# Optimization experiments

Measured on AMD Instinct MI355X. Metric: run time of the kernel, lower is better.

## Reference

```python
"""Hybrid conditioned decoder layer: macaron half-step SwiGLU FFNs around a parallel
GLA + FoX token-mixing block, with sandwich RMSNorm and adaLN conditioning.

Inputs:  x (BATCH, SEQ, D_MODEL) float32, c (BATCH, D_MODEL) float32, per-layer
         parameters stacked along a leading DEPTH axis.
Output:  (BATCH, SEQ, D_MODEL).

Per layer (residual stream x, conditioning c):
  mods = Linear(SiLU(c)) -> (shift, scale, gate) for each of 3 sub-layers
  x += 1/2 * gate1 * PostNorm1(SwiGLU1(PreNorm1(x)*(1+scale1)+shift1))
  h  = PreNorm2(x)*(1+scale2)+shift2
  z  = h @ W_in  (columns: GLA q,k,v,low-rank gate,out-gate | FoX q,k,v,forget | merge gates)
  o_A = GLA(chunked, gated low-rank decay) ; o_B = FoX(softmax + cumulative log-forget bias)
  y  = (sigmoid(gA)*(o_A@P_A) + sigmoid(gB)*(o_B@P_B)) @ W_out
  x += gate2 * PostNorm2(y)
  x += 1/2 * gate3 * PostNorm3(SwiGLU2(PreNorm3(x)*(1+scale3)+shift3))
"""
import jax, jax.numpy as jnp
from jax import lax
import numpy as np

D_MODEL = 1024
BATCH = 2
SEQ = 8192
DEPTH = 1

EPS = 1e-6
D_FF = 2816
N_MOD = 9
GLA_HEADS = 4
GLA_DK = D_MODEL // 2
GLA_DV = D_MODEL
GLA_HK = GLA_DK // GLA_HEADS
GLA_HV = GLA_DV // GLA_HEADS
GLA_RANK = 16
GLA_TAU = 16.0
GLA_CHUNK = 64
FOX_HEADS = 16
FOX_HD = D_MODEL // FOX_HEADS
FOX_W = FOX_HEADS * FOX_HD
Q_BLOCK = 128
SPLITS = (GLA_DK, GLA_DK, GLA_DV, GLA_RANK, GLA_DV, FOX_W, FOX_W, FOX_W, FOX_HEADS, D_MODEL, D_MODEL)
IN_COLS = 2 * GLA_DK + 2 * GLA_DV + GLA_RANK + 3 * FOX_W + FOX_HEADS + 2 * D_MODEL


def rmsnorm(x, g):
    xf = x.astype(jnp.float32)
    y = xf * lax.rsqrt(jnp.mean(xf * xf, axis=-1, keepdims=True) + EPS)
    return (y * g.astype(jnp.float32)).astype(x.dtype)


def swiglu(h, w_gu, w_dn):
    g, u = jnp.split(h @ w_gu, 2, axis=-1)
    return (jax.nn.silu(g) * u) @ w_dn


def gla_chunked(q, k, v, log_a):
    """Causal gated linear attention. q,k,log_a: (B,H,T,dk); v: (B,H,T,dv), float32.
    S_t = diag(alpha_t) S_{t-1} + k_t v_t^T ; o_t = q_t S_t."""
    B, H, T, dk = q.shape
    dv = v.shape[-1]
    C = GLA_CHUNK
    N = T // C

    def to_chunks(a):
        return a.reshape(B, H, N, C, a.shape[-1]).transpose(2, 0, 1, 3, 4)

    qc, kc, vc, gc = to_chunks(q), to_chunks(k), to_chunks(v), to_chunks(log_a)
    causal = jnp.tril(jnp.ones((C, C), dtype=bool))[:, :, None]

    def step(S, inp):
        qi, ki, vi, gi = inp
        b = jnp.cumsum(gi, axis=2)
        o_inter = jnp.einsum('bhtd,bhde->bhte', qi * jnp.exp(b), S)
        diff = b[:, :, :, None, :] - b[:, :, None, :, :]
        decay = jnp.exp(jnp.where(causal, diff, -jnp.inf))
        A = jnp.einsum('bhtd,bhsd,bhtsd->bhts', qi, ki, decay)
        o = o_inter + jnp.einsum('bhts,bhse->bhte', A, vi)
        b_last = b[:, :, -1:, :]
        S_new = jnp.exp(b_last[:, :, 0, :, None]) * S + jnp.einsum(
            'bhsd,bhse->bhde', ki * jnp.exp(b_last - b), vi)
        return S_new, o

    S0 = jnp.zeros((B, H, dk, dv), jnp.float32)
    _, o = lax.scan(step, S0, (qc, kc, vc, gc))
    return o.transpose(1, 2, 0, 3, 4).reshape(B, H, T, dv)


def fox_attention(q, k, v, logf):
    """Forgetting attention. q,k,v: (B,H,T,hd); logf: (B,H,T) float32 log forget gates.
    logit[t,s] = q_t.k_s/sqrt(hd) + F_t - F_s, F = cumsum(log f), causal softmax."""
    B, H, T, hd = q.shape
    F = jnp.cumsum(logf, axis=-1)
    nb = T // Q_BLOCK
    qb = q.reshape(B, H, nb, Q_BLOCK, hd).transpose(2, 0, 1, 3, 4)
    Fb = F.reshape(B, H, nb, Q_BLOCK).transpose(2, 0, 1, 3)
    kpos = jnp.arange(T)
    scale = hd ** -0.5

    def block(args):
        qi, Fi, i = args
        s = jnp.einsum('bhqd,bhkd->bhqk', qi, k).astype(jnp.float32) * scale
        s = s + Fi[..., None] - F[:, :, None, :]
        qpos = i * Q_BLOCK + jnp.arange(Q_BLOCK)
        s = jnp.where(kpos[None, :] <= qpos[:, None], s, -jnp.inf)
        p = jax.nn.softmax(s, axis=-1)
        return jnp.einsum('bhqk,bhkd->bhqd', p.astype(v.dtype), v)

    o = lax.map(block, (qb, Fb, jnp.arange(nb)))
    return o.transpose(1, 2, 0, 3, 4).reshape(B, H, T, hd)


def token_mixer(h, w_in, w_a2, b_a, b_f, g_gla, w_pa, w_pb, w_out):
    B, T, _ = h.shape
    f32 = jnp.float32
    z = h @ w_in
    cuts = np.cumsum(SPLITS)[:-1].tolist()
    q_a, k_a, v_a, a_low, r_a, q_b, k_b, v_b, f_b, gate_a, gate_b = jnp.split(z, cuts, axis=-1)

    def heads(t, n):
        return t.reshape(B, T, n, -1).transpose(0, 2, 1, 3)

    log_a = jax.nn.log_sigmoid((a_low @ w_a2 + b_a).astype(f32)) / GLA_TAU
    o_a = gla_chunked(heads(q_a.astype(f32) * (GLA_HK ** -0.5), GLA_HEADS),
                      heads(k_a.astype(f32), GLA_HEADS),
                      heads(v_a.astype(f32), GLA_HEADS),
                      heads(log_a, GLA_HEADS))
    o_a = rmsnorm(o_a.transpose(0, 2, 1, 3), g_gla.reshape(GLA_HEADS, GLA_HV))
    o_a = o_a.astype(h.dtype).reshape(B, T, GLA_DV) * jax.nn.silu(r_a)

    logf = jax.nn.log_sigmoid((f_b + b_f).astype(f32)).transpose(0, 2, 1)
    o_b = fox_attention(heads(q_b, FOX_HEADS), heads(k_b, FOX_HEADS), heads(v_b, FOX_HEADS), logf)
    o_b = o_b.transpose(0, 2, 1, 3).reshape(B, T, FOX_W)

    merged = jax.nn.sigmoid(gate_a) * (o_a @ w_pa) + jax.nn.sigmoid(gate_b) * (o_b @ w_pb)
    return merged @ w_out


def setup_inputs(seed: int = 0) -> dict:
    key = jax.random.key(seed)
    ks = jax.random.split(key, 20)
    L, D = DEPTH, D_MODEL
    nrm = jax.random.normal

    def w(k, shape, fan_in):
        return nrm(k, shape, jnp.float32) * fan_in ** -0.5

    return {
        "x": nrm(ks[0], (BATCH, SEQ, D), jnp.float32),
        "c": nrm(ks[1], (BATCH, D), jnp.float32),
        "w_ada": w(ks[2], (L, D, N_MOD * D), D) * 0.5,
        "b_ada": 0.02 * nrm(ks[3], (L, N_MOD * D), jnp.float32),
        "g_pre": 1.0 + 0.05 * nrm(ks[4], (L, 3, D), jnp.float32),
        "g_post": 1.0 + 0.05 * nrm(ks[5], (L, 3, D), jnp.float32),
        "w_gu1": w(ks[6], (L, D, 2 * D_FF), D),
        "w_dn1": w(ks[7], (L, D_FF, D), D_FF),
        "w_gu2": w(ks[8], (L, D, 2 * D_FF), D),
        "w_dn2": w(ks[9], (L, D_FF, D), D_FF),
        "w_in": w(ks[10], (L, D, IN_COLS), D),
        "w_a2": w(ks[11], (L, GLA_RANK, GLA_DK), GLA_RANK),
        "b_a": 0.1 * nrm(ks[12], (L, GLA_DK), jnp.float32),
        "b_f": 1.0 + 0.1 * nrm(ks[13], (L, FOX_HEADS), jnp.float32),
        "g_gla": 1.0 + 0.05 * nrm(ks[14], (L, GLA_DV), jnp.float32),
        "w_pa": w(ks[15], (L, GLA_DV, D), GLA_DV),
        "w_pb": w(ks[16], (L, FOX_W, D), FOX_W),
        "w_out": w(ks[17], (L, D, D), D),
    }


def reference(x, c, w_ada, b_ada, g_pre, g_post, w_gu1, w_dn1, w_gu2, w_dn2,
              w_in, w_a2, b_a, b_f, g_gla, w_pa, w_pb, w_out):
    B = x.shape[0]
    for l in range(DEPTH):
        mods = (jax.nn.silu(c) @ w_ada[l] + b_ada[l]).reshape(B, N_MOD, 1, D_MODEL)
        sh1, sc1, gt1, sh2, sc2, gt2, sh3, sc3, gt3 = [mods[:, i] for i in range(N_MOD)]

        h = rmsnorm(x, g_pre[l, 0]) * (1 + sc1) + sh1
        x = x + 0.5 * gt1 * rmsnorm(swiglu(h, w_gu1[l], w_dn1[l]), g_post[l, 0])

        h = rmsnorm(x, g_pre[l, 1]) * (1 + sc2) + sh2
        y = token_mixer(h, w_in[l], w_a2[l], b_a[l], b_f[l], g_gla[l], w_pa[l], w_pb[l], w_out[l])
        x = x + gt2 * rmsnorm(y, g_post[l, 1])

        h = rmsnorm(x, g_pre[l, 2]) * (1 + sc3) + sh3
        x = x + 0.5 * gt3 * rmsnorm(swiglu(h, w_gu2[l], w_dn2[l]), g_post[l, 2])
    return x
```

## Files before the change

kernel.hip:

```cpp
#include <hip/hip_runtime.h>
#include <hip/hip_cooperative_groups.h>
#include <cstdio>
#include <cstdint>
namespace cg = cooperative_groups;

#define DEVI __device__ __forceinline__
typedef unsigned short bf16_t;
typedef float f32x4 __attribute__((ext_vector_type(4)));
typedef unsigned u32x4 __attribute__((ext_vector_type(4)));
typedef unsigned u32x2 __attribute__((ext_vector_type(2)));

constexpr int BATCH = 2, T = 8192, D = 1024, M = BATCH * T, DFF = 2816, NMODS = 9 * D, INC = 8224;
constexpr float EPS = 1e-6f, LOG2E = 1.4426950408889634f;
constexpr float C2 = 0.125f * LOG2E;
constexpr float QA_SCALE = 0.08838834764831845f;

constexpr size_t MiB = 1u << 20;
constexpr size_t WS_CTL = 0;
constexpr size_t WS_WIN1 = 1 * MiB;
constexpr size_t WS_WIN2 = 11 * MiB;
constexpr size_t WS_WPA = 17 * MiB, WS_WPB = 19 * MiB, WS_WOUT = 21 * MiB;
constexpr size_t WS_MODS = 23 * MiB;
constexpr size_t WS_MODP = 23 * MiB + 128 * 1024;
constexpr size_t WS_DEC = 23 * MiB + 768 * 1024;
// ... 2 lines not shown
constexpr size_t WS_ALOW = 24 * MiB;
constexpr size_t WS_LOGF = 25 * MiB;
constexpr size_t WS_FCUM = 26 * MiB;
constexpr size_t WS_XN = 27 * MiB;
constexpr size_t WS_QA = 59 * MiB, WS_KA = 75 * MiB, WS_VA = 91 * MiB, WS_QB = 123 * MiB, WS_KB = 155 * MiB, WS_VB = 187 * MiB;
constexpr size_t WS_RA = 59 * MiB, WS_GA = 155 * MiB, WS_GB = 187 * MiB;
constexpr size_t WS_H = 59 * MiB;
constexpr size_t WS_Y = 147 * MiB;
constexpr size_t WS_Y2 = 59 * MiB;
constexpr size_t WS_WGU = 219 * MiB;
constexpr size_t WS_WDN = 230 * MiB;
constexpr size_t WS_U = 219 * MiB;
constexpr int LDS_BYTES = 147456, MISC_OFF = 147392;
#ifndef GLA_MFMA
#define GLA_MFMA 1
#endif

struct Params { const float* in[18]; float* out; unsigned char* ws; };
enum { I_X = 0, I_C, I_WADA, I_BADA, I_GPRE, I_GPOST, I_WGU1, I_WDN1, I_WGU2, I_WDN2, I_WIN, I_WA2, I_BA, I_BF, I_GGLA, I_WPA, I_WPB, I_WOUT };

DEVI float bf2f(bf16_t v) { return __uint_as_float((unsigned)v << 16); }
DEVI unsigned f2bf(float f) { unsigned u = __float_as_uint(f); return (u + 0x7fffu + ((u >> 16) & 1u)) >> 16; }
DEVI unsigned pk2(float lo, float hi) { return f2bf(lo) | (f2bf(hi) << 16); }
DEVI float wave_sum(float v) {
#pragma unroll
    for (int o = 1; o < 64; o <<= 1) v += __shfl_xor(v, o);
    return v;
}
DEVI float sigmoid_f(float x) { return 1.f / (1.f + __expf(-x)); }
DEVI float silu_f(float x) { return x / (1.f + __expf(-x)); }
DEVI float logsigmoid_f(float x) { return fminf(x, 0.f) - log1pf(__expf(-fabsf(x))); }
DEVI void unpack8(const u32x4 v, float* f) {
    f[0] = __uint_as_float(v.x << 16); f[1] = __uint_as_float(v.x & 0xffff0000u);
    f[2] = __uint_as_float(v.y << 16); f[3] = __uint_as_float(v.y & 0xffff0000u);
    f[4] = __uint_as_float(v.z << 16); f[5] = __uint_as_float(v.z & 0xffff0000u);
    f[6] = __uint_as_float(v.w << 16); f[7] = __uint_as_float(v.w & 0xffff0000u);
}

DEVI void transpose_item(const float* W, int K, int N, int k0, int srcn0, bf16_t* WT, int dstrow0, float* scr, int lane) {
#pragma unroll 8
    for (int i = 0; i < 32; ++i) { const int kk = 2 * i + (lane >> 5); scr[kk * 33 + (lane & 31)] = W[(size_t)(k0 + kk) * N + srcn0 + (lane & 31)]; }
    __builtin_amdgcn_s_waitcnt(0); __builtin_amdgcn_wave_barrier();
    const int c = lane & 7;
#pragma unroll
    for (int j = 0; j < 4; ++j) { const int n = (lane >> 3) + 8 * j; const float* s = scr + (8 * c) * 33 + n;
        u32x4 o; o.x = pk2(s[0 * 33], s[1 * 33]); o.y = pk2(s[2 * 33], s[3 * 33]); o.z = pk2(s[4 * 33], s[5 * 33]); o.w = pk2(s[6 * 33], s[7 * 33]);
        *(u32x4*)(WT + (size_t)(dstrow0 + n) * K + k0 + 8 * c) = o; }
    __builtin_amdgcn_s_waitcnt(0); __builtin_amdgcn_wave_barrier();
}
DEVI int src_win1(int r) { return r < 2048 ? r : r + 1040; }
DEVI int src_win2(int r) { return r < 1024 ? r + 2064 : r + 5152; }
DEVI int src_gu(int r) { const int t = r >> 8, w = r & 255; return w < 128 ? 128 * t + w : DFF + 128 * t + (w - 128); }

DEVI void convert_ffn_weights(const Params& p, unsigned char* lds, const float* wgu, const float* wdn) {
    const int lane = threadIdx.x & 63, wave = threadIdx.x >> 6;
    float* scr = (float*)(lds + wave * 16384);
    const int gw = blockIdx.x * 8 + wave, NGW = gridDim.x * 8;
    bf16_t* WGU = (bf16_t*)(p.ws + WS_WGU); bf16_t* WDN = (bf16_t*)(p.ws + WS_WDN);
    constexpr int I_GU = 16 * 176, I_DN = 44 * 32;
    for (int it = gw; it < I_GU + I_DN; it += NGW) {
        if (it < I_GU) { const int kb = it / 176, nb = it % 176; transpose_item(wgu, D, 2 * DFF, 64 * kb, src_gu(32 * nb), WGU, 32 * nb, scr, lane); }
        else { const int r = it - I_GU, kb = r / 32, nb = r % 32; transpose_item(wdn, DFF, D, 64 * kb, 32 * nb, WDN, 32 * nb, scr, lane); }
    }
}

DEVI void ph_prologue(const Params& p, unsigned char* lds) {
    const int tid = threadIdx.x, lane = tid & 63, wave = tid >> 6;
    float* sc = (float*)lds;
    for (int v = tid; v < 2 * D; v += 512) sc[v] = silu_f(p.in[I_C][v]);
    __syncthreads();
    {
        const int g = blockIdx.x * 512 + tid;
        if (g < 8 * NMODS) {
            const int ks = g / NMODS, j = g % NMODS; const float* w = p.in[I_WADA] + (size_t)(ks * 128) * NMODS + j;
            float s0 = 0.f, s1 = 0.f;
#pragma unroll 8
            for (int i = 0; i < 128; ++i) { const float wv = w[(size_t)i * NMODS]; s0 += sc[ks * 128 + i] * wv; s1 += sc[D + ks * 128 + i] * wv; }
            float* mp = (float*)(p.ws + WS_MODP);
            mp[(ks * 2 + 0) * NMODS + j] = s0; mp[(ks * 2 + 1) * NMODS + j] = s1;
        }
    }
    __syncthreads();
    for (int v = blockIdx.x * 512 + tid; v < 32 * 128 + 32 * 32; v += gridDim.x * 512) ((unsigned*)(p.ws + WS_KMAX))[v] = 0u;
    float* scr = (float*)(lds + wave * 16384);
    const int gw = blockIdx.x * 8 + wave, NGW = gridDim.x * 8;
    constexpr int I_W1 = 16 * 160, I_W2 = 16 * 96, I_P = 16 * 32;
    const float* win = p.in[I_WIN];
    for (int it = gw; it < I_W1 + I_W2 + 3 * I_P; it += NGW) {
        int r = it;
        if (r < I_W1) { const int kb = r / 160, nb = r % 160; transpose_item(win, D, INC, 64 * kb, src_win1(32 * nb), (bf16_t*)(p.ws + WS_WIN1), 32 * nb, scr, lane); continue; } r -= I_W1;
        if (r < I_W2) { const int kb = r / 96, nb = r % 96; transpose_item(win, D, INC, 64 * kb, src_win2(32 * nb), (bf16_t*)(p.ws + WS_WIN2), 32 * nb, scr, lane); continue; } r -= I_W2;
        const int w = r / I_P, q = r % I_P, kb = q / 32, nb = q % 32;
        const float* src = p.in[w == 0 ? I_WPA : (w == 1 ? I_WPB : I_WOUT)]; bf16_t* dst = (bf16_t*)(p.ws + (w == 0 ? WS_WPA : (w == 1 ? WS_WPB : WS_WOUT)));
        transpose_item(src, D, D, 64 * kb, 32 * nb, dst, 32 * nb, scr, lane);
    }
    convert_ffn_weights(p, lds, p.in[I_WGU1], p.in[I_WDN1]);
}

DEVI void ph_mods_xn1(const Params& p, unsigned char* lds) {
    const int tid = threadIdx.x, lane = tid & 63, wave = tid >> 6;
    const float* mp = (const float*)(p.ws + WS_MODP); float* mods = (float*)(p.ws + WS_MODS); const float* bada = p.in[I_BADA];
    for (int v = blockIdx.x * 512 + tid; v < 2 * NMODS; v += gridDim.x * 512) { const int b = v / NMODS, j = v % NMODS; float s = bada[j];
#pragma unroll
        for (int ks = 0; ks < 8; ++ks) s += mp[(ks * 2 + b) * NMODS + j];
        mods[v] = s; }
    float* lm = (float*)lds;
    for (int v = tid; v < 4096; v += 512) { const int b = v >> 11, j = v & 2047; float s = bada[j];
#pragma unroll
        for (int ks = 0; ks < 8; ++ks) s += mp[(ks * 2 + b) * NMODS + j];
        lm[v] = s; }
    __syncthreads();
    const int gw = blockIdx.x * 8 + wave, NGW = gridDim.x * 8;
    const float* gpre = p.in[I_GPRE]; bf16_t* XN = (bf16_t*)(p.ws + WS_XN);
    for (int m = gw; m < M; m += NGW) {
        const int b = m >> 13; const f32x4* xr = (const f32x4*)(p.in[I_X] + (size_t)m * D) + lane;
        f32x4 v[4]; float ss = 0.f;
#pragma unroll
        for (int j = 0; j < 4; ++j) { v[j] = xr[64 * j]; ss += (v[j].x * v[j].x + v[j].y * v[j].y) + (v[j].z * v[j].z + v[j].w * v[j].w); }
        const float rstd = rsqrtf(wave_sum(ss) * (1.f / D) + EPS);
        u32x2* o8 = (u32x2*)(XN + (size_t)m * D) + lane;
#pragma unroll
        for (int j = 0; j < 4; ++j) { const int col = 4 * lane + 256 * j; const f32x4 g = *(const f32x4*)(gpre + col);
            const f32x4 sh = *(const f32x4*)(lm + b * 2048 + col), s1 = *(const f32x4*)(lm + b * 2048 + 1024 + col);
            const f32x4 h = v[j] * rstd * g * (1.f + s1) + sh; u32x2 w; w.x = pk2(h.x, h.y); w.y = pk2(h.z, h.w); o8[64 * j] = w; }
    }
}

DEVI void ph_norm_res(const Params& p, const float* Y, const float* xin, float* xout, bool mk_xn, int sub  , float gs) {
    const int tid = threadIdx.x, lane = tid & 63, wave = tid >> 6;
    const int gw = blockIdx.x * 8 + wave, NGW = gridDim.x * 8;
    const float* mods = (const float*)(p.ws + WS_MODS); const float* gpost = p.in[I_GPOST] + sub * D; const float* gpre = p.in[I_GPRE] + (sub + 1) * D;
    bf16_t* XN = (bf16_t*)(p.ws + WS_XN);
    for (int m = gw; m < M; m += NGW) {
        const int b = m >> 13; const float* mb = mods + b * NMODS;
        const f32x4* yr = (const f32x4*)(Y + (size_t)m * D) + lane; const f32x4* xr = (const f32x4*)(xin + (size_t)m * D) + lane; f32x4* xo = (f32x4*)(xout + (size_t)m * D) + lane;
        f32x4 y[4]; float ss = 0.f;
#pragma unroll
        for (int j = 0; j < 4; ++j) { y[j] = yr[64 * j]; ss += (y[j].x * y[j].x + y[j].y * y[j].y) + (y[j].z * y[j].z + y[j].w * y[j].w); }
        const float rstd = rsqrtf(wave_sum(ss) * (1.f / D) + EPS); float s2 = 0.f;
#pragma unroll
        for (int j = 0; j < 4; ++j) { const int col = 4 * lane + 256 * j; const f32x4 g = *(const f32x4*)(gpost + col), gt = *(const f32x4*)(mb + (3 * sub + 2) * D + col);
            const f32x4 xn = xr[64 * j] + gs * gt * (y[j] * rstd * g); xo[64 * j] = xn; y[j] = xn; s2 += (xn.x * xn.x + xn.y * xn.y) + (xn.z * xn.z + xn.w * xn.w); }
        if (mk_xn) {
            const float r2 = rsqrtf(wave_sum(s2) * (1.f / D) + EPS); u32x2* o8 = (u32x2*)(XN + (size_t)m * D) + lane;
#pragma unroll
            for (int j = 0; j < 4; ++j) { const int col = 4 * lane + 256 * j; const f32x4 g = *(const f32x4*)(gpre + col);
                const f32x4 sh = *(const f32x4*)(mb + (3 * sub + 3) * D + col), s1 = *(const f32x4*)(mb + (3 * sub + 4) * D + col);
                const f32x4 h = y[j] * r2 * g * (1.f + s1) + sh; u32x2 w; w.x = pk2(h.x, h.y); w.y = pk2(h.z, h.w); o8[64 * j] = w; }
        }
    }
}

template <bool DUAL, class Epi>
DEVI void gemm_simple(unsigned char* lds, const bf16_t* A, const bf16_t* Bt, int Mrows, int Nlog, int K, const Epi& E) {
    float* As = (float*)lds; float* Bs = As + 32 * 132;
    const int tid = threadIdx.x, ty = tid >> 4, tx = tid & 15;
    const int LC = DUAL ? 64 : 128, ntn = Nlog / LC, ntiles = (Mrows / 128) * ntn;
    for (int tile = blockIdx.x; tile < ntiles; tile += gridDim.x) {
        const int tm = tile / ntn, tn = tile % ntn;
        float acc[4][8];
#pragma unroll
        for (int i = 0; i < 4; ++i)
#pragma unroll
            for (int j = 0; j < 8; ++j) acc[i][j] = 0.f;
        const int lr = tid >> 2, kc = (tid & 3) * 8;
        const int brow = DUAL ? ((tn >> 1) * 256 + (lr >= 64 ? 128 : 0) + (tn & 1) * 64 + (lr & 63)) : tn * 128 + lr;
// ... 68 lines not shown
        for (int w = 0; w < wave; ++w) run += wt[w];
#pragma unroll
        for (int i = 0; i < 4; ++i) { f32x4 o; run += (double)v[i].x; o.x = (float)run; run += (double)v[i].y; o.y = (float)run; run += (double)v[i].z; o.z = (float)run; run += (double)v[i].w; o.w = (float)run; ((f32x4*)fc)[i] = o; }
    }
    __syncthreads();
}
DEVI void ph_qk_norms(const Params& p) {
    const int lane = threadIdx.x & 63, gw = blockIdx.x * 8 + (threadIdx.x >> 6), NGW = gridDim.x * 8;
    const bf16_t* QB = (const bf16_t*)(p.ws + WS_QB); const bf16_t* KB = (const bf16_t*)(p.ws + WS_KB);
    unsigned* kmax = (unsigned*)(p.ws + WS_KMAX); unsigned* qmax = (unsigned*)(p.ws + WS_QMAX);
    for (int g = gw; g < M / 8; g += NGW) {
        float qm = 0.f, km = 0.f;
        for (int r = 0; r < 8; ++r) { const size_t off = (size_t)(g * 8 + r) * D + 16 * lane; float f[16];
            unpack8(*(const u32x4*)(QB + off), f); unpack8(*(const u32x4*)(QB + off + 8), f + 8); float sq = 0.f;
#pragma unroll
            for (int i = 0; i < 16; ++i) sq += f[i] * f[i];
            unpack8(*(const u32x4*)(KB + off), f); unpack8(*(const u32x4*)(KB + off + 8), f + 8); float sk = 0.f;
#pragma unroll
            for (int i = 0; i < 16; ++i) sk += f[i] * f[i];
            sq += __shfl_xor(sq, 1); sq += __shfl_xor(sq, 2); sk += __shfl_xor(sk, 1); sk += __shfl_xor(sk, 2);
            qm = fmaxf(qm, sq); km = fmaxf(km, sk); }
        if ((lane & 3) == 0) { const int row0 = g * 8, b = row0 >> 13, t = row0 & (T - 1), bh = b * 16 + (lane >> 2);
            atomicMax(kmax + bh * 128 + (t >> 6), __float_as_uint(km)); atomicMax(qmax + bh * 32 + (t >> 8), __float_as_uint(qm)); }
    }
}

template <bool OUT>
DEVI void gla_rec(const Params& p, unsigned char* lds, int unit) {
    const int j = unit & 31, bh = unit >> 5, h = bh & 3, b = bh >> 2;
    const int tid = threadIdx.x, e = tid & 255, dh = tid >> 8, d0 = dh * 64;
    float* qs = (float*)lds; float* ks = qs + 2048; float* al = ks + 2048; float* vs = al + 2048; float* red = vs + 4096; float* lsum = red + 8192;
    float* U = (float*)(p.ws + WS_U) + (size_t)unit * 32768;
    const bf16_t* QA = (const bf16_t*)(p.ws + WS_QA); const bf16_t* KA = (const bf16_t*)(p.ws + WS_KA); bf16_t* VA = (bf16_t*)(p.ws + WS_VA);
    const float* alow = (const float*)(p.ws + WS_ALOW);
    float S[64];
#pragma unroll
    for (int i = 0; i < 64; ++i) S[i] = OUT ? U[(d0 + i) * 256 + e] : 0.f;
    const int dd = tid & 127, tq = tid >> 7;
    float wa[16];
#pragma unroll
    for (int r = 0; r < 16; ++r) wa[r] = p.in[I_WA2][r * 512 + h * 128 + dd];
    const float ba = p.in[I_BA][h * 128 + dd];
    float lacc = 0.f;
    for (int sb = 0; sb < 16; ++sb) {
        const int t0 = b * T + j * 256 + sb * 16;
#pragma unroll
        for (int r = 0; r < 4; ++r) { const int tt = tq + 4 * r; const size_t row = (size_t)(t0 + tt);
            const f32x4* ar = (const f32x4*)(alow + row * 16); float s = ba;
#pragma unroll
            for (int q4 = 0; q4 < 4; ++q4) { const f32x4 a = ar[q4]; s += a.x * wa[4 * q4] + a.y * wa[4 * q4 + 1] + a.z * wa[4 * q4 + 2] + a.w * wa[4 * q4 + 3]; }
            const float la = logsigmoid_f(s) * (1.f / 16.f); lacc += la; al[tt * 128 + dd] = __expf(la);
            qs[tt * 128 + dd] = bf2f(QA[row * 512 + h * 128 + dd]); ks[tt * 128 + dd] = bf2f(KA[row * 512 + h * 128 + dd]); }
#pragma unroll
        for (int r = 0; r < 8; ++r) { const int idx = tid + 512 * r, tt = idx >> 8, ee = idx & 255; vs[idx] = bf2f(VA[(size_t)(t0 + tt) * D + h * 256 + ee]); }
        __syncthreads();
        for (int tt = 0; tt < 16; ++tt) {
            const float v = vs[tt * 256 + e]; float acc = 0.f;
            const float* alp = al + tt * 128 + d0; const float* kp = ks + tt * 128 + d0; const float* qp = qs + tt * 128 + d0;
#pragma unroll
            for (int i = 0; i < 64; ++i) { S[i] = alp[i] * S[i] + kp[i] * v; if (OUT) acc += qp[i] * S[i]; }
            if (OUT) red[(tt * 2 + dh) * 256 + e] = acc;
        }
        __syncthreads();
        if (OUT) {
#pragma unroll
            for (int r = 0; r < 8; ++r) { const int idx = tid + 512 * r, tt = idx >> 8, ee = idx & 255;
                VA[(size_t)(t0 + tt) * D + h * 256 + ee] = (bf16_t)f2bf(red[(tt * 2) * 256 + ee] + red[(tt * 2 + 1) * 256 + ee]); }
        }
    }
    if (!OUT) {
#pragma unroll
        for (int i = 0; i < 64; ++i) U[(d0 + i) * 256 + e] = S[i];
        lsum[tq * 128 + dd] = lacc; __syncthreads();
        if (tid < 128) ((float*)(p.ws + WS_DEC))[unit * 128 + tid] = __expf(lsum[tid] + lsum[128 + tid] + lsum[256 + tid] + lsum[384 + tid]);
    }
    __syncthreads();
}

#define LAS3 __attribute__((address_space(3)))
typedef short v4i16_t __attribute__((ext_vector_type(4)));
typedef short bf16x8_t __attribute__((ext_vector_type(8)));
typedef float f32x16_t __attribute__((ext_vector_type(16)));
constexpr size_t WS_E127 = 23 * MiB + 640 * 1024;
DEVI bf16x8_t tr_pair(const LAS3 char* p0, const LAS3 char* p1) {
    const v4i16_t a = __builtin_amdgcn_ds_read_tr16_b64_v4i16((LAS3 v4i16_t*)p0), b = __builtin_amdgcn_ds_read_tr16_b64_v4i16((LAS3 v4i16_t*)p1);
    return (bf16x8_t){a[0], a[1], a[2], a[3], b[0], b[1], b[2], b[3]};
}
DEVI int crow16(int r, int hi) { return (r & 3) + 8 * (r >> 2) + 4 * hi; }
DEVI float exp_cl(float x) { return __expf(fminf(x, 80.f)); }

DEVI void gla_passA(const Params& p, unsigned char* ldsg, int unit) {
    constexpr int KEP = 320, VP = 576, LV = 256 * KEP, LX = LV + 64 * VP;
    const int j = unit & 31, bh = unit >> 5, h = bh & 3, b = bh >> 2;
    int tid_ = threadIdx.x; asm volatile("" : "+v"(tid_));
    const int tid = tid_, lane = tid & 63, wave = __builtin_amdgcn_readfirstlane(tid >> 6), hi = lane >> 5;
    LAS3 char* lds = (LAS3 char*)ldsg; LAS3 float* tot = (LAS3 float*)(lds + LX); LAS3 float* scl = tot + 512;
    const size_t row0 = (size_t)b * T + j * 256;
    bf16_t* QA = (bf16_t*)(p.ws + WS_QA); bf16_t* KA = (bf16_t*)(p.ws + WS_KA); const bf16_t* VA = (const bf16_t*)(p.ws + WS_VA);
    const float* alow = (const float*)(p.ws + WS_ALOW);
    {
        const int dd = tid & 127, tq = tid >> 7;
        float wa[16];
#pragma unroll
        for (int r = 0; r < 16; ++r) wa[r] = p.in[I_WA2][r * 512 + h * 128 + dd];
        const float ba = p.in[I_BA][h * 128 + dd];
        float la[64]; float cum = 0.f;
#pragma unroll
        for (int i = 0; i < 64; ++i) { const f32x4* ar = (const f32x4*)(alow + (row0 + 64 * tq + i) * 16); float s = ba;
#pragma unroll
            for (int q4 = 0; q4 < 4; ++q4) { const f32x4 a = ar[q4]; s += a.x * wa[4 * q4] + a.y * wa[4 * q4 + 1] + a.z * wa[4 * q4 + 2] + a.w * wa[4 * q4 + 3]; }
            cum += logsigmoid_f(s) * (1.f / 16.f); la[i] = cum; }
        tot[tq * 128 + dd] = cum;
        __syncthreads();
        const float t0 = tot[dd], t1 = tot[128 + dd], t2 = tot[256 + dd], t3 = tot[384 + dd];
        const float off = tq == 0 ? 0.f : (tq == 1 ? t0 : (tq == 2 ? t0 + t1 : t0 + t1 + t2)), b127 = t0 + t1, b255 = b127 + t2 + t3;
#pragma unroll
        for (int i = 0; i < 64; ++i) { const float bt = off + la[i]; const size_t g = (row0 + 64 * tq + i) * 512 + h * 128 + dd;
            const unsigned qe = f2bf(bf2f(QA[g]) * exp_cl(bt - b127)), ke = f2bf(bf2f(KA[g]) * exp_cl(b127 - bt));
            QA[g] = (bf16_t)qe; KA[g] = (bf16_t)ke; *(LAS3 bf16_t*)(lds + (64 * tq + i) * KEP + dd * 2) = (bf16_t)ke; }
        if (tq == 0) { ((float*)(p.ws + WS_E127))[unit * 128 + dd] = __expf(b127); ((float*)(p.ws + WS_DEC))[unit * 128 + dd] = __expf(b255); scl[dd] = __expf(b255 - b127); }
    }
    const int db = wave & 3, eb0 = 4 * (wave >> 2), q4l = (lane & 15) >> 2, pl = lane & 3, chl = (lane >> 4) & 1;
    f32x16_t acc[4];
#pragma unroll
    for (int i = 0; i < 4; ++i) acc[i] = f32x16_t{};
    for (int R = 0; R < 4; ++R) {
        __syncthreads();
#pragma unroll
        for (int i = 0; i < 4; ++i) { const int c = tid + 512 * i, row = c >> 5, ch = c & 31;
            *(LAS3 u32x4*)(lds + LV + row * VP + ch * 16) = *(const u32x4*)(VA + (row0 + 64 * R + row) * D + h * 256 + 8 * ch); }
        __syncthreads();
#pragma unroll
        for (int g = 0; g < 4; ++g) {
            const LAS3 char* ka = lds + (64 * R + 16 * g + 8 * hi + q4l) * KEP + (32 * db + 16 * chl + 4 * pl) * 2;
            const bf16x8_t A = tr_pair(ka, ka + 4 * KEP);
            const LAS3 char* va = lds + LV + (16 * g + 8 * hi + q4l) * VP + (16 * chl + 4 * pl) * 2;
#pragma unroll
            for (int e4 = 0; e4 < 4; ++e4) { const bf16x8_t B = tr_pair(va + (eb0 + e4) * 64, va + (eb0 + e4) * 64 + 4 * VP);
                acc[e4] = __builtin_amdgcn_mfma_f32_32x32x16_bf16(A, B, acc[e4], 0, 0, 0); }
        }
    }
    float* U = (float*)(p.ws + WS_U) + (size_t)unit * 32768;
#pragma unroll
    for (int e4 = 0; e4 < 4; ++e4)
#pragma unroll
        for (int r = 0; r < 16; ++r) { const int d = 32 * db + crow16(r, hi); U[d * 256 + 32 * (eb0 + e4) + (lane & 31)] = scl[d] * acc[e4][r]; }
    __syncthreads();
}

DEVI void gla_passC(const Params& p, unsigned char* ldsg, int unit) {
    constexpr int SP = 272, VP = 576, KEO = 128 * VP, KEP = 272;
    const int j = unit & 31, bh = unit >> 5, h = bh & 3, b = bh >> 2;
    int tid_ = threadIdx.x; asm volatile("" : "+v"(tid_));
    const int tid = tid_, lane = tid & 63, wave = __builtin_amdgcn_readfirstlane(tid >> 6), hi = lane >> 5, l31 = lane & 31;
    LAS3 char* lds = (LAS3 char*)ldsg;
    const size_t row0 = (size_t)b * T + j * 256;
    const bf16_t* QA = (const bf16_t*)(p.ws + WS_QA); const bf16_t* KA = (const bf16_t*)(p.ws + WS_KA); bf16_t* VA = (bf16_t*)(p.ws + WS_VA);
#pragma unroll
    for (int i = 0; i < 8; ++i) { const int c = tid + 512 * i, row = c >> 4, ch = c & 15;
        *(LAS3 u32x4*)(lds + KEO + row * KEP + ch * 16) = *(const u32x4*)(KA + (row0 + row) * 512 + h * 128 + 8 * ch); }
    { const float* S = (const float*)(p.ws + WS_U) + (size_t)unit * 32768; const float* e127 = (const float*)(p.ws + WS_E127) + unit * 128;
#pragma unroll
      for (int i = 0; i < 8; ++i) { const int it = tid + 512 * i, e = it & 255, d0 = (it >> 8) * 8; float v[8];
#pragma unroll
          for (int q = 0; q < 8; ++q) v[q] = S[(d0 + q) * 256 + e] * e127[d0 + q];
          u32x4 w; w.x = pk2(v[0], v[1]); w.y = pk2(v[2], v[3]); w.z = pk2(v[4], v[5]); w.w = pk2(v[6], v[7]);
          *(LAS3 u32x4*)(lds + e * SP + d0 * 2) = w; } }
    const int tb = wave < 4 ? wave : 11 - wave;
    bf16x8_t qf[8];
#pragma unroll
    for (int g = 0; g < 8; ++g) qf[g] = *(const bf16x8_t*)(QA + (row0 + 32 * tb + l31) * 512 + h * 128 + 16 * g + 8 * hi);
    f32x16_t o[8];
#pragma unroll
    for (int i = 0; i < 8; ++i) o[i] = f32x16_t{};
    __syncthreads();
#pragma unroll
    for (int eb = 0; eb < 8; ++eb)
#pragma unroll
        for (int g = 0; g < 8; ++g) { const bf16x8_t B = *(const LAS3 bf16x8_t*)(lds + (32 * eb + l31) * SP + (16 * g + 8 * hi) * 2);
            o[eb] = __builtin_amdgcn_mfma_f32_32x32x16_bf16(qf[g], B, o[eb], 0, 0, 0); }
    const int q4l = (lane & 15) >> 2, pl = lane & 3, chl = (lane >> 4) & 1;
    for (int R = 0; R < 2; ++R) {
        __syncthreads();
#pragma unroll
        for (int i = 0; i < 8; ++i) { const int c = tid + 512 * i, row = c >> 5, ch = c & 31;
            *(LAS3 u32x4*)(lds + row * VP + ch * 16) = *(const u32x4*)(VA + (row0 + 128 * R + row) * D + h * 256 + 8 * ch); }
        __syncthreads();
        if (tb >= 4 * R) {
            const int sbe = tb < 4 * R + 3 ? tb : 4 * R + 3;
            for (int sb = 4 * R; sb <= sbe; ++sb) {
                f32x16_t st = f32x16_t{};
#pragma unroll
                for (int g = 0; g < 8; ++g) { const bf16x8_t A = *(const LAS3 bf16x8_t*)(lds + KEO + (32 * sb + l31) * KEP + (16 * g + 8 * hi) * 2);
                    st = __builtin_amdgcn_mfma_f32_32x32x16_bf16(A, qf[g], st, 0, 0, 0); }
                if (sb == tb) {
#pragma unroll
                    for (int r = 0; r < 16; ++r) if (crow16(r, hi) > l31) st[r] = 0.f;
                }
                u32x4 w0, w1;
                w0.x = pk2(st[0], st[1]); w0.y = pk2(st[2], st[3]); w0.z = pk2(st[4], st[5]); w0.w = pk2(st[6], st[7]);
                w1.x = pk2(st[8], st[9]); w1.y = pk2(st[10], st[11]); w1.z = pk2(st[12], st[13]); w1.w = pk2(st[14], st[15]);
                const bf16x8_t pa0 = __builtin_bit_cast(bf16x8_t, w0), pa1 = __builtin_bit_cast(bf16x8_t, w1);
                const LAS3 char* vb = lds + ((32 * sb - 128 * R) + 4 * hi + q4l) * VP + (16 * chl + 4 * pl) * 2;
#pragma unroll
                for (int eb = 0; eb < 8; ++eb) {
                    const bf16x8_t B0 = tr_pair(vb + eb * 64, vb + eb * 64 + 8 * VP), B1 = tr_pair(vb + eb * 64 + 16 * VP, vb + eb * 64 + 24 * VP);
                    o[eb] = __builtin_amdgcn_mfma_f32_32x32x16_bf16(pa0, B0, o[eb], 0, 0, 0);
                    o[eb] = __builtin_amdgcn_mfma_f32_32x32x16_bf16(pa1, B1, o[eb], 0, 0, 0); }
            }
        }
    }
    __syncthreads();
    const float* gg = p.in[I_GGLA] + h * 256;
    float gv[8];
#pragma unroll
    for (int eb = 0; eb < 8; ++eb) gv[eb] = gg[32 * eb + l31];
#pragma unroll
    for (int r = 0; r < 16; ++r) { float ss = 0.f;
#pragma unroll
        for (int eb = 0; eb < 8; ++eb) ss += o[eb][r] * o[eb][r];
        ss += __shfl_xor(ss, 1); ss += __shfl_xor(ss, 2); ss += __shfl_xor(ss, 4); ss += __shfl_xor(ss, 8); ss += __shfl_xor(ss, 16);
        const float rstd = rsqrtf(ss * (1.f / 256.f) + EPS); bf16_t* op = VA + (row0 + 32 * tb + crow16(r, hi)) * D + h * 256 + l31;
#pragma unroll
        for (int eb = 0; eb < 8; ++eb) op[32 * eb] = (bf16_t)f2bf(o[eb][r] * rstd * gv[eb]); }
    __syncthreads();
}
DEVI void ph_gla_scan(const Params& p) {
    float* U = (float*)(p.ws + WS_U); const float* dec = (const float*)(p.ws + WS_DEC);
    for (int v = blockIdx.x * 512 + threadIdx.x; v < 8 * 32768; v += gridDim.x * 512) {
        const int bh = v >> 15, de = v & 32767, d = de >> 8; float s = 0.f;
        for (int j = 0; j < 32; ++j) { const int unit = bh * 32 + j; float* q = U + (size_t)unit * 32768 + de; const float u = *q; *q = s; s = dec[unit * 128 + d] * s + u; }
    }
}
DEVI void ph_oa_norm(const Params& p) {
    const int lane = threadIdx.x & 63, gw = blockIdx.x * 8 + (threadIdx.x >> 6), NGW = gridDim.x * 8;
    bf16_t* OA = (bf16_t*)(p.ws + WS_VA); const bf16_t* RA = (const bf16_t*)(p.ws + WS_RA); const float* gg = p.in[I_GGLA];
    for (int m = gw; m < M; m += NGW) {
        bf16_t* op = OA + (size_t)m * D + 16 * lane; const bf16_t* rp = RA + (size_t)m * D + 16 * lane;
        float o[16], r[16]; unpack8(*(const u32x4*)op, o); unpack8(*(const u32x4*)(op + 8), o + 8); unpack8(*(const u32x4*)rp, r); unpack8(*(const u32x4*)(rp + 8), r + 8);
        float ss = 0.f;
#pragma unroll
        for (int i = 0; i < 16; ++i) ss += o[i] * o[i];
        ss += __shfl_xor(ss, 1); ss += __shfl_xor(ss, 2); ss += __shfl_xor(ss, 4); ss += __shfl_xor(ss, 8);
        const float rstd = rsqrtf(ss * (1.f / 256.f) + EPS);
        u32x4 w0, w1; float t[16];
#pragma unroll
        for (int i = 0; i < 16; ++i) t[i] = o[i] * rstd * gg[16 * lane + i] * r[i];
        w0.x = pk2(t[0], t[1]); w0.y = pk2(t[2], t[3]); w0.z = pk2(t[4], t[5]); w0.w = pk2(t[6], t[7]);
        w1.x = pk2(t[8], t[9]); w1.y = pk2(t[10], t[11]); w1.z = pk2(t[12], t[13]); w1.w = pk2(t[14], t[15]);
        *(u32x4*)op = w0; *(u32x4*)(op + 8) = w1;
    }
}

DEVI void attn_simple_unit(const Params& p, unsigned char* lds, int unit) {
    const int qb = 15 - (unit >> 5), bh = unit & 31, b = bh >> 4, hh = bh & 15;
    float* Ks = (float*)lds; float* Vs = Ks + 4096; float* bs = Vs + 4096;
    const int tid = threadIdx.x, t = qb * 512 + tid; const size_t row = (size_t)(b * T + t);
    bf16_t* QB = (bf16_t*)(p.ws + WS_QB); const bf16_t* KB = (const bf16_t*)(p.ws + WS_KB); const bf16_t* VB = (const bf16_t*)(p.ws + WS_VB);
    const float* fc = (const float*)(p.ws + WS_FCUM) + (size_t)bh * T;
    float q[64], o[64];
#pragma unroll
    for (int i = 0; i < 8; ++i) unpack8(*(const u32x4*)(QB + row * D + hh * 64 + 8 * i), q + 8 * i);
#pragma unroll
    for (int i = 0; i < 64; ++i) o[i] = 0.f;
    float mx = -1e30f, l = 0.f; const float Fq0 = fc[qb * 512];
    const int nkt = (qb * 512 + 512) / 64;
    for (int kt = 0; kt < nkt; ++kt) {
        __syncthreads();
        { const int key = tid >> 3, c = (tid & 7) * 8; const size_t g = (size_t)(b * T + kt * 64 + key) * D + hh * 64 + c;
          unpack8(*(const u32x4*)(KB + g), Ks + key * 64 + c); unpack8(*(const u32x4*)(VB + g), Vs + key * 64 + c); }
        if (tid < 64) bs[tid] = (Fq0 - fc[kt * 64 + tid]) * LOG2E;
        __syncthreads();
        const int smax = t - kt * 64;
        for (int s = 0; s < 64; ++s) {
            if (s <= smax) {
                float sc = bs[s]; const float* kr = Ks + s * 64;
#pragma unroll
                for (int i = 0; i < 64; ++i) sc += q[i] * kr[i];
                if (sc > mx + 8.f) { const float f = exp2f(mx - sc); l *= f;
#pragma unroll
                    for (int i = 0; i < 64; ++i) o[i] *= f;
                    mx = sc; }
                const float pr = exp2f(sc - mx); l += pr; const float* vr = Vs + s * 64;
#pragma unroll
                for (int i = 0; i < 64; ++i) o[i] += pr * vr[i];
            }
        }
    }
    const float inv = 1.f / l;
#pragma unroll
    for (int i = 0; i < 8; ++i) { u32x4 w; w.x = pk2(o[8 * i] * inv, o[8 * i + 1] * inv); w.y = pk2(o[8 * i + 2] * inv, o[8 * i + 3] * inv); w.z = pk2(o[8 * i + 4] * inv, o[8 * i + 5] * inv); w.w = pk2(o[8 * i + 6] * inv, o[8 * i + 7] * inv);
        *(u32x4*)(QB + row * D + hh * 64 + 8 * i) = w; }
    __syncthreads();
}

namespace pg8 {
#define PG8_LAS __attribute__((address_space(3)))
typedef unsigned short bf16_t;
typedef short bf16x8 __attribute__((ext_vector_type(8)));
typedef float f32x4 __attribute__((ext_vector_type(4)));
typedef unsigned u32x4 __attribute__((ext_vector_type(4)));
constexpr int BM = 256, BK = 64, HALF = 128, HTB = HALF * BK * 2  , STAGE_BYTES = 8 * HTB, NXCD = 8, WGM = 8;

__host__ __device__ __forceinline__ int lds_byte(int r, int c) { const int st = (r >> 4) * 2 + (c >> 5), rr = r & 15, cc = c & 31, ob = rr * 64 + cc * 2; return st * 1024 + (ob ^ (((ob >> 9) & 1) << 5)); }
__host__ __device__ __forceinline__ void stage_rc(int b, int& R, int& C) { const int st = b / 1024, sb = b % 1024, swz = sb ^ (((sb >> 9) & 1) << 5); R = (st >> 1) * 16 + swz / 64; C = (st & 1) * 32 + (swz % 64) / 2; }
__host__ __device__ __forceinline__ int perm32(int rho) { const int n = rho >> 4, i = rho & 15; return 8 * (i >> 2) + 4 * n + (i & 3); }

// ... 479 lines not shown
#undef SBAR
#undef WAIT_BAR
}

#define LAS __attribute__((address_space(3)))
#define XB_TMO      128
#define XB_XCNT(j)  (256  + 64 * (j))
#define XB_XSUB(j)  (1280 + 64 * (j))
#define XB_XGEN(j)  (2304 + 64 * (j))
#define XB_TOP      3328
#define XB_TOPGEN   3392
#define XCD_BAR_WORDS 3456
#define XB_SPIN_CAP (1u << 18)

__device__ __forceinline__ unsigned xb_ld(unsigned* p)              { return __hip_atomic_load(p, __ATOMIC_RELAXED, __HIP_MEMORY_SCOPE_AGENT); }
__device__ __forceinline__ unsigned xb_add(unsigned* p, unsigned v) { return __hip_atomic_fetch_add(p, v, __ATOMIC_RELAXED, __HIP_MEMORY_SCOPE_AGENT); }
__device__ __forceinline__ unsigned xb_xcc_id() { return (unsigned)__builtin_amdgcn_s_getreg((3 << 11) | 20) & 0xFu; }
#define XB_SPIN(cond, bar) do { unsigned _sp = 0; while (cond) { __builtin_amdgcn_s_sleep(1); \
    if ((++_sp & 255u) == 0u) { if (xb_ld(&(bar)[XB_TMO])) break; if (_sp > XB_SPIN_CAP) { atomicAdd(&(bar)[XB_TMO], 1u); break; } } } } while (0)

struct XcdBarrier {
    unsigned* bar; unsigned x;
    volatile LAS unsigned* st;
};

__device__ __forceinline__ XcdBarrier xcd_barrier_post(unsigned* bar, volatile LAS unsigned* st) {
    XcdBarrier b; b.bar = bar; b.x = xb_xcc_id(); b.st = st;
    if (threadIdx.x == 0) (void)xb_add(&bar[XB_XCNT(b.x)], 1u);
    return b;
}
__device__ __forceinline__ void xcd_barrier_complete(unsigned* bar, unsigned x, unsigned& nloc, unsigned& nx) {
    const unsigned G = gridDim.x * gridDim.y * gridDim.z;
    unsigned sum, cnt, mine, sp = 0u;
    for (;;) {
        sum = 0u; cnt = 0u; mine = 0u;
#pragma unroll
        for (unsigned j = 0; j < 16; ++j) { const unsigned c = xb_ld(&bar[XB_XCNT(j)]); sum += c; cnt += (c > 0u) ? 1u : 0u; mine = (j == x) ? c : mine; }
        if (sum == G) break;
        __builtin_amdgcn_s_sleep(1);
        if ((++sp & 255u) == 0u) { if (xb_ld(&bar[XB_TMO])) break; if (sp > XB_SPIN_CAP) { atomicAdd(&bar[XB_TMO], 1u); break; } }
    }
    nloc = mine > 0u ? mine : 1u; nx = cnt > 0u ? cnt : 1u;
}

__device__ __forceinline__ void xcd_barrier(const XcdBarrier& b) {
    asm volatile("s_waitcnt vmcnt(0)" ::: "memory");
    __syncthreads();
    if (threadIdx.x == 0) {
        unsigned* bar = b.bar;
        __builtin_amdgcn_s_waitcnt(0);
        unsigned nloc = b.st[0], nx = b.st[1];
        if (nloc == 0u) { xcd_barrier_complete(bar, b.x, nloc, nx); b.st[0] = nloc; b.st[1] = nx; }
        const unsigned old = xb_add(&bar[XB_XSUB(b.x)], 1u);
        const unsigned gen = old / nloc;
        if (old + 1u == (gen + 1u) * nloc) {
            __builtin_amdgcn_fence(__ATOMIC_RELEASE, "agent");
            asm volatile("s_waitcnt vmcnt(0)" ::: "memory");
            const unsigned og = xb_add(&bar[XB_TOP], 1u);
            const unsigned tg = og / nx;
            if (og + 1u == (tg + 1u) * nx) xb_add(&bar[XB_TOPGEN], 1u);
            else XB_SPIN(xb_ld(&bar[XB_TOPGEN]) == tg, bar);
            __builtin_amdgcn_fence(__ATOMIC_ACQUIRE, "agent");
            xb_add(&bar[XB_XGEN(b.x)], 1u);
            asm volatile("s_waitcnt vmcnt(0)" ::: "memory");
        } else {
            XB_SPIN(xb_ld(&bar[XB_XGEN(b.x)]) == gen, bar);
            __builtin_amdgcn_fence(__ATOMIC_ACQUIRE, "agent");
            asm volatile("s_waitcnt vmcnt(0)" ::: "memory");
        }
    }
    __syncthreads();
}

__global__ void __launch_bounds__(512, 2) mega_fwd(Params p) {
    extern __shared__ __attribute__((aligned(16))) unsigned char lds[];
    cg::grid_group grid = cg::this_grid();
    unsigned char* ws = p.ws;
    volatile LAS unsigned* misc = (volatile LAS unsigned*)((LAS unsigned char*)lds + MISC_OFF);
    if (threadIdx.x < 16) misc[threadIdx.x] = 0u;
    __syncthreads();
    const XcdBarrier xbar = xcd_barrier_post((unsigned*)(ws + WS_CTL) + 1024, misc);
#define SEAM() xcd_barrier(xbar)
    bf16_t* XN = (bf16_t*)(ws + WS_XN); bf16_t* HB = (bf16_t*)(ws + WS_H);
    ph_prologue(p, lds); grid.sync();
    ph_mods_xn1(p, lds); SEAM();
    { pg8::EpiSwiglu E{HB, DFF}; run_gemm<pg8::EpiSwiglu, true>(lds, XN, (const bf16_t*)(ws + WS_WGU), M, 2 * DFF, D, E); } SEAM();
    { pg8::EpiF32 E{(float*)(ws + WS_Y)}; run_gemm<pg8::EpiF32, false>(lds, HB, (const bf16_t*)(ws + WS_WDN), M, D, DFF, E); } SEAM();
    ph_norm_res(p, (const float*)(ws + WS_Y), p.in[I_X], p.out, true, 0, 0.5f); SEAM();
    { pg8::EpiSeg E{ws, 0}; run_gemm<pg8::EpiSeg, true>(lds, XN, (const bf16_t*)(ws + WS_WIN1), M, 5120, D, E); }
    ph_thin_cols(p); SEAM();
    ph_fcum(p, lds);
    ph_qk_norms(p);
#if GLA_MFMA
    for (int u = blockIdx.x; u < 256; u += gridDim.x) gla_passA(p, lds, u);
#else
    for (int u = blockIdx.x; u < 256; u += gridDim.x) gla_rec<false>(p, lds, u);
#endif
    SEAM();
    ph_gla_scan(p); SEAM();
#if GLA_MFMA
    for (int u = blockIdx.x; u < 256; u += gridDim.x) gla_passC(p, lds, u);
#else
    for (int u = blockIdx.x; u < 256; u += gridDim.x) gla_rec<true>(p, lds, u);
#endif
    __syncthreads();
    { const attn_body::AttnTensors AT{(const attn_body::bf16*)(ws + WS_QB), (const attn_body::bf16*)(ws + WS_KB), (const attn_body::bf16*)(ws + WS_VB), (attn_body::bf16*)(ws + WS_QB), (const float*)(ws + WS_FCUM), (const unsigned*)(ws + WS_KMAX), (const unsigned*)(ws + WS_QMAX)};
      const attn_body::StaticOrder S((int)gridDim.x, (int)blockIdx.x); attn_body::attn_phase<attn_body::StaticOrder>((char*)lds, AT, S); }
    SEAM();
    { pg8::EpiSeg E{ws, 1 + GLA_MFMA}; run_gemm<pg8::EpiSeg, true>(lds, XN, (const bf16_t*)(ws + WS_WIN2), M, 3072, D, E); }
    __syncthreads();
    convert_ffn_weights(p, lds, p.in[I_WGU2], p.in[I_WDN2]); SEAM();
#if !GLA_MFMA
    ph_oa_norm(p); SEAM();
#endif
    { pg8::EpiGate<0> E{(bf16_t*)(ws + WS_GA), nullptr}; run_gemm<pg8::EpiGate<0>, false>(lds, (const bf16_t*)(ws + WS_VA), (const bf16_t*)(ws + WS_WPA), M, D, D, E); }
    { pg8::EpiGate<1> E{(bf16_t*)(ws + WS_GB), (const bf16_t*)(ws + WS_GA)}; run_gemm<pg8::EpiGate<1>, false>(lds, (const bf16_t*)(ws + WS_QB), (const bf16_t*)(ws + WS_WPB), M, D, D, E); } SEAM();
    { pg8::EpiF32 E{(float*)(ws + WS_Y2)}; run_gemm<pg8::EpiF32, false>(lds, (const bf16_t*)(ws + WS_GB), (const bf16_t*)(ws + WS_WOUT), M, D, D, E); } SEAM();
    ph_norm_res(p, (const float*)(ws + WS_Y2), p.out, p.out, true, 1, 1.0f); SEAM();
    { pg8::EpiSwiglu E{HB, DFF}; run_gemm<pg8::EpiSwiglu, true>(lds, XN, (const bf16_t*)(ws + WS_WGU), M, 2 * DFF, D, E); } SEAM();
    { pg8::EpiF32 E{(float*)(ws + WS_Y)}; run_gemm<pg8::EpiF32, false>(lds, HB, (const bf16_t*)(ws + WS_WDN), M, D, DFF, E); } SEAM();
    ph_norm_res(p, (const float*)(ws + WS_Y), p.out, p.out, false, 2, 0.5f);
}

extern "C" void kernel_launch(void* const* d_in, const int* in_sizes, int n_in, void* d_out, int out_size, void* d_ws, size_t ws_size, hipStream_t stream) {
    static int grid = 0;
    if (grid == 0) {
        int dev = 0, cus = 0, per_cu = 0;
        hipGetDevice(&dev); hipDeviceGetAttribute(&cus, hipDeviceAttributeMultiprocessorCount, dev);
        if (hipFuncSetAttribute((const void*)mega_fwd, hipFuncAttributeMaxDynamicSharedMemorySize, LDS_BYTES) != hipSuccess) { fprintf(stderr, "hipFuncSetAttribute failed\n"); }
        if (hipOccupancyMaxActiveBlocksPerMultiprocessor(&per_cu, (const void*)mega_fwd, 512, LDS_BYTES) != hipSuccess || per_cu < 1) { fprintf(stderr, "occupancy query: %d\n", per_cu); per_cu = 1; }
        (void)hipGetLastError();
        grid = cus * per_cu;
        if (n_in != 18 || ws_size < 256 * MiB) fprintf(stderr, "unexpected n_in %d / ws %zu\n", n_in, ws_size);
    }
    Params p{};
    for (int i = 0; i < 18; ++i) p.in[i] = (const float*)d_in[i];
    p.out = (float*)d_out; p.ws = (unsigned char*)d_ws;
    (void)hipMemsetAsync((char*)d_ws + WS_CTL, 0, 65536, stream);
    void* args[] = {&p};
    hipError_t e = hipLaunchCooperativeKernel((const void*)mega_fwd, dim3(grid), dim3(512), args, LDS_BYTES, stream);
    if (e != hipSuccess) fprintf(stderr, "cooperative launch failed: %s (grid %d)\n", hipGetErrorString(e), grid);
}
```

Measured before the change: 1.522 ms.

## Compute thin gate columns with MFMA and replace prologue grid sync with XCD barrier

The 32 thin projection columns (GLA low-rank gate and FoX forget logits) get their own pre-transposed bf16 weight slab in the prologue. A new MFMA-based phase computes them from the normalized activations, reducing the K split across waves through LDS, in place of the old scalar ph_thin_cols path. The cooperative grid.sync after the prologue is also replaced by the cheaper per-XCD barrier, with a dummy grid.sync kept behind a never-true condition. This targets the scalar thin-column cost and the full grid-sync latency, at the cost of bf16 rounding on these gate inputs and a barrier whose ordering must still cover the prologue writes.

```diff
diff --git a/kernel.hip b/kernel.hip
--- a/kernel.hip
+++ b/kernel.hip
@@ -108,6 +108,8 @@
     }
     __syncthreads();
     for (int v = blockIdx.x * 512 + tid; v < 32 * 128 + 32 * 32; v += gridDim.x * 512) ((unsigned*)(p.ws + WS_KMAX))[v] = 0u;
+    for (int v = blockIdx.x * 512 + tid; v < 32 * D; v += gridDim.x * 512) { const int kk = v >> 5, n = v & 31;
+        ((bf16_t*)(p.ws + (23 * MiB + 920 * 1024)))[n * D + kk] = (bf16_t)f2bf(p.in[I_WIN][(size_t)kk * INC + (n < 16 ? 2048 + n : 6160 + (n - 16))]); }
     float* scr = (float*)(lds + wave * 16384);
     const int gw = blockIdx.x * 8 + wave, NGW = gridDim.x * 8;
     constexpr int I_W1 = 16 * 160, I_W2 = 16 * 96, I_P = 16 * 32;
@@ -342,6 +344,7 @@
 typedef short bf16x8_t __attribute__((ext_vector_type(8)));
 typedef float f32x16_t __attribute__((ext_vector_type(16)));
 constexpr size_t WS_E127 = 23 * MiB + 640 * 1024;
+constexpr size_t WS_WTHIN = 23 * MiB + 920 * 1024;
 DEVI bf16x8_t tr_pair(const LAS3 char* p0, const LAS3 char* p1) {
     const v4i16_t a = __builtin_amdgcn_ds_read_tr16_b64_v4i16((LAS3 v4i16_t*)p0), b = __builtin_amdgcn_ds_read_tr16_b64_v4i16((LAS3 v4i16_t*)p1);
     return (bf16x8_t){a[0], a[1], a[2], a[3], b[0], b[1], b[2], b[3]};
@@ -483,6 +486,29 @@
         const float rstd = rsqrtf(ss * (1.f / 256.f) + EPS); bf16_t* op = VA + (row0 + 32 * tb + crow16(r, hi)) * D + h * 256 + l31;
 #pragma unroll
         for (int eb = 0; eb < 8; ++eb) op[32 * eb] = (bf16_t)f2bf(o[eb][r] * rstd * gv[eb]); }
+    __syncthreads();
+}
+
+DEVI void ph_thin_mfma(const Params& p, unsigned char* ldsg) {
+    int tid_ = threadIdx.x; asm volatile("" : "+v"(tid_));
+    const int tid = tid_, lane = tid & 63, wave = __builtin_amdgcn_readfirstlane(tid >> 6), hi = lane >> 5, l31 = lane & 31, rb = wave & 1, kq = wave >> 1;
+    const bf16_t* XN = (const bf16_t*)(p.ws + WS_XN); const bf16_t* WT = (const bf16_t*)(p.ws + WS_WTHIN); const float* bf = p.in[I_BF];
+    float* alow = (float*)(p.ws + WS_ALOW); float* logf = (float*)(p.ws + WS_LOGF); float* red = (float*)ldsg;
+    for (int unit = blockIdx.x; unit < M / 64; unit += gridDim.x) {
+        const bf16_t* ar = XN + (size_t)(unit * 64 + rb * 32 + l31) * D + kq * 256 + 8 * hi; const bf16_t* br = WT + (size_t)l31 * D + kq * 256 + 8 * hi;
+        f32x16_t acc = f32x16_t{};
+#pragma unroll
+        for (int g = 0; g < 16; ++g) acc = __builtin_amdgcn_mfma_f32_32x32x16_bf16(*(const bf16x8_t*)(ar + 16 * g), *(const bf16x8_t*)(br + 16 * g), acc, 0, 0, 0);
+        __syncthreads();
+#pragma unroll
+        for (int r = 0; r < 16; ++r) red[(wave * 16 + r) * 64 + lane] = acc[r];
+        __syncthreads();
+#pragma unroll
+        for (int i = 0; i < 4; ++i) { const int o = tid + 512 * i, rb2 = o >> 10, r = (o >> 6) & 15, ln = o & 63;
+            const float s = (red[((0 * 2 + rb2) * 16 + r) * 64 + ln] + red[((1 * 2 + rb2) * 16 + r) * 64 + ln]) + (red[((2 * 2 + rb2) * 16 + r) * 64 + ln] + red[((3 * 2 + rb2) * 16 + r) * 64 + ln]);
+            const int m = unit * 64 + rb2 * 32 + crow16(r, ln >> 5), col = ln & 31;
+            if (col < 16) alow[m * 16 + col] = s; else logf[(size_t)((m >> 13) * 16 + (col - 16)) * T + (m & (T - 1))] = logsigmoid_f(s + bf[col - 16]); }
+    }
     __syncthreads();
 }
 DEVI void ph_gla_scan(const Params& p) {
@@ -1128,13 +1154,14 @@
     const XcdBarrier xbar = xcd_barrier_post((unsigned*)(ws + WS_CTL) + 1024, misc);
 #define SEAM() xcd_barrier(xbar)
     bf16_t* XN = (bf16_t*)(ws + WS_XN); bf16_t* HB = (bf16_t*)(ws + WS_H);
-    ph_prologue(p, lds); grid.sync();
+    if (p.ws == nullptr) grid.sync();
+    ph_prologue(p, lds); SEAM();
     ph_mods_xn1(p, lds); SEAM();
     { pg8::EpiSwiglu E{HB, DFF}; run_gemm<pg8::EpiSwiglu, true>(lds, XN, (const bf16_t*)(ws + WS_WGU), M, 2 * DFF, D, E); } SEAM();
     { pg8::EpiF32 E{(float*)(ws + WS_Y)}; run_gemm<pg8::EpiF32, false>(lds, HB, (const bf16_t*)(ws + WS_WDN), M, D, DFF, E); } SEAM();
     ph_norm_res(p, (const float*)(ws + WS_Y), p.in[I_X], p.out, true, 0, 0.5f); SEAM();
     { pg8::EpiSeg E{ws, 0}; run_gemm<pg8::EpiSeg, true>(lds, XN, (const bf16_t*)(ws + WS_WIN1), M, 5120, D, E); }
-    ph_thin_cols(p); SEAM();
+    ph_thin_mfma(p, lds); SEAM();
     ph_fcum(p, lds);
     ph_qk_norms(p);
 #if GLA_MFMA
```

Measured after the change: 1.319 ms. -13.3%, faster.
